# Kernel optimization log

Measured on AMD Instinct MI355X. Metric: run time of the kernel, lower is better.

Reference implementation:

```python
"""Hybrid bidirectional encoder layer with parallel head groups (Hymba-style).

Each layer is a Conformer-style macaron:
  x = x + 1/2 * SwiGLU_1(RMSNorm(x))
  h = RMSNorm(x); p = h @ w_in, whose columns are split into
      [attention q | k | v | hyena v | hyena x1 | hyena x2]
      attention group: GQA (8 q heads, 2 kv heads, head_dim 128), per-head
        RMS-normalised q/k, 2-D axial rotary (row = t // GRID_W, col = t % GRID_W),
        bidirectional softmax attention swept in 128-query blocks
      hyena group: order-2 Hyena, centred width-3 depthwise short conv on
        (v, x1, x2), two-sided implicit long filters (FFN over sinusoidal
        position features times exponential decay, separate fwd/bwd params),
        applied by FFT with zero padding to 2L
  x = x + W_out(concat[RMSNorm_g(attn), RMSNorm_g(hyena)])
  x = x + 1/2 * SwiGLU_2(RMSNorm(x))
followed by a final RMSNorm.
Inputs: x_prompt (BATCH, SEQ, D_MODEL), x_sample (DEC_BATCH, DEC_SEQ, D_MODEL).
Outputs: (y_prompt (BATCH, SEQ, D_MODEL), y_sample (DEC_BATCH, DEC_SEQ, D_MODEL)).
"""
import math
import jax, jax.numpy as jnp
from jax import lax

D_MODEL = 2048
BATCH = 2
SEQ = 4096
DEPTH = 1
DEC_BATCH = 4
DEC_SEQ = 8192

GRID_W = 64
D_ATTN = D_MODEL // 2
D_HYENA = D_MODEL - D_ATTN
HEAD_DIM = 128
N_Q_HEADS = D_ATTN // HEAD_DIM
N_KV_HEADS = 2
Q_PER_KV = N_Q_HEADS // N_KV_HEADS
ROPE_HALF = HEAD_DIM // 2
ROPE_THETA = 10000.0
Q_BLOCK = 128
HYENA_ORDER = 2
SHORT_CONV = 3
FILTER_EMB = 33
FILTER_HIDDEN = 64
DECAY_MIN = -math.log(1e-2) / 1.5
DECAY_MAX = -math.log(1e-2) / 0.3
D_FF = 5632
EPS = 1e-6
D_KV = N_KV_HEADS * HEAD_DIM
D_IN_PROJ = D_ATTN + 2 * D_KV + (HYENA_ORDER + 1) * D_HYENA


def rmsnorm(x, g):
    xf = x.astype(jnp.float32)
    y = xf * lax.rsqrt(jnp.mean(xf * xf, axis=-1, keepdims=True) + EPS)
    return (y * g.astype(jnp.float32)).astype(x.dtype)


def swiglu(h, w13, w2):
    gate, up = jnp.split(h @ w13, 2, axis=-1)
    return (jax.nn.silu(gate) * up) @ w2


def axial_rope_tables(L):
    rows = L // GRID_W
    row = jnp.repeat(jnp.arange(rows, dtype=jnp.float32), GRID_W)
    col = jnp.tile(jnp.arange(GRID_W, dtype=jnp.float32), rows)
    inv = ROPE_THETA ** (-jnp.arange(0, ROPE_HALF, 2, dtype=jnp.float32) / ROPE_HALF)
    ang_r = row[:, None] * inv[None]
    ang_c = col[:, None] * inv[None]
    return jnp.cos(ang_r), jnp.sin(ang_r), jnp.cos(ang_c), jnp.sin(ang_c)


def rotate(x, cos, sin):
    x1, x2 = jnp.split(x, 2, axis=-1)
    c = cos[None, :, None, :]
    s = sin[None, :, None, :]
    return jnp.concatenate([x1 * c - x2 * s, x2 * c + x1 * s], axis=-1)


def apply_axial_rope(x, tabs):
    cr, sr, cc, sc = tabs
    xf = x.astype(jnp.float32)
    out = jnp.concatenate([rotate(xf[..., :ROPE_HALF], cr, sr),
                           rotate(xf[..., ROPE_HALF:], cc, sc)], axis=-1)
    return out.astype(x.dtype)


def block_attention(q, k, v):
    B, L, _, _ = q.shape
    nb = L // Q_BLOCK
    qb = q.reshape(B, nb, Q_BLOCK, N_KV_HEADS, Q_PER_KV, HEAD_DIM).transpose(1, 0, 2, 3, 4, 5)

    def one_block(qi):
        s = jnp.einsum('bqkgd,bskd->bkgqs', qi, k).astype(jnp.float32)
        p = jax.nn.softmax(s, axis=-1).astype(v.dtype)
        return jnp.einsum('bkgqs,bskd->bqkgd', p, v)

    o = lax.map(one_block, qb)
    return o.transpose(1, 0, 2, 3, 4, 5).reshape(B, L, N_Q_HEADS * HEAD_DIM)


def short_conv(x, w, b):
    xp = jnp.pad(x, ((0, 0), (1, 1), (0, 0)))
    return xp[:, :-2] * w[0] + xp[:, 1:-1] * w[1] + xp[:, 2:] * w[2] + b


def hyena_filters(L, w1, b1, w2, b2, w3, freq, decay):
    f32 = jnp.float32
    t01 = jnp.linspace(0.0, 1.0, L, dtype=f32)[:, None]
    bands = (FILTER_EMB - 1) // 2
    fr = jnp.linspace(1e-4, bands - 1, bands, dtype=f32)[None]
    w = 2.0 * math.pi * jnp.arange(L, dtype=f32)[:, None] / L
    feats = jnp.concatenate([t01, jnp.cos(fr * w), -jnp.sin(fr * w)], axis=-1)
    fq = freq.astype(f32)
    h = jnp.sin(fq * (feats @ w1.astype(f32) + b1.astype(f32)))
    h = jnp.sin(fq * (h @ w2.astype(f32) + b2.astype(f32)))
    h = (h @ w3.astype(f32)).reshape(L, 2, HYENA_ORDER, D_HYENA)
    h = h * jnp.exp(-t01[:, :, None, None] * jnp.abs(decay.astype(f32))[None])
    fwd, bwd = h[:, 0], h[:, 1]
    kfull = jnp.concatenate([fwd, jnp.zeros((1, HYENA_ORDER, D_HYENA), f32), bwd[1:][::-1]], axis=0)
    return kfull / jnp.sum(jnp.abs(kfull), axis=0, keepdims=True)


def fftconv(z, kf, d):
    L = z.shape[1]
    zf = z.astype(jnp.float32)
    Z = jnp.fft.rfft(zf, n=2 * L, axis=1)
    K = jnp.fft.rfft(kf, axis=0)
    y = jnp.fft.irfft(Z * K[None], n=2 * L, axis=1)[:, :L]
    return (y + zf * d.astype(jnp.float32)).astype(z.dtype)


def encoder_layer(x, ffn1_norm, ffn1_w13, ffn1_w2, mix_norm, w_in, q_norm, k_norm,
                  conv_w, conv_b, filt_w1, filt_b1, filt_w2, filt_b2, filt_w3, filt_freq,
                  hyena_decay, hyena_bias, group_out_norm, w_out,
                  ffn2_norm, ffn2_w13, ffn2_w2):
    B, L, _ = x.shape
    x = x + 0.5 * swiglu(rmsnorm(x, ffn1_norm), ffn1_w13, ffn1_w2)
    h = rmsnorm(x, mix_norm)
    p = h @ w_in
    q = p[..., :D_ATTN].reshape(B, L, N_Q_HEADS, HEAD_DIM)
    k = p[..., D_ATTN:D_ATTN + D_KV].reshape(B, L, N_KV_HEADS, HEAD_DIM)
    v = p[..., D_ATTN + D_KV:D_ATTN + 2 * D_KV].reshape(B, L, N_KV_HEADS, HEAD_DIM)
    hy = p[..., D_ATTN + 2 * D_KV:]
    tabs = axial_rope_tables(L)
    q = apply_axial_rope(rmsnorm(q, q_norm), tabs) * (HEAD_DIM ** -0.5)
    k = apply_axial_rope(rmsnorm(k, k_norm), tabs)
    attn_out = block_attention(q, k, v)
    hy = short_conv(hy, conv_w, conv_b)
    hv, hx1, hx2 = jnp.split(hy, 3, axis=-1)
    kf = hyena_filters(L, filt_w1, filt_b1, filt_w2, filt_b2, filt_w3, filt_freq, hyena_decay)
    z = hx1 * fftconv(hv, kf[:, 0], hyena_bias[0])
    hyena_out = hx2 * fftconv(z, kf[:, 1], hyena_bias[1])
    merged = jnp.concatenate([rmsnorm(attn_out, group_out_norm[:D_ATTN]),
                              rmsnorm(hyena_out, group_out_norm[D_ATTN:])], axis=-1)
    x = x + merged @ w_out
    x = x + 0.5 * swiglu(rmsnorm(x, ffn2_norm), ffn2_w13, ffn2_w2)
    return x


def setup_inputs(seed: int = 0) -> dict:
    key = jax.random.key(seed)
    ks = jax.random.split(key, 32)
    f32 = jnp.float32

    def nrm(k, shape, scale):
        return jax.random.normal(k, shape, f32) * scale

    def gain(k, shape):
        return 1.0 + 0.02 * jax.random.normal(k, shape, f32)

    rates = jnp.linspace(DECAY_MIN, DECAY_MAX, D_HYENA, dtype=f32)
    return {
        "x_prompt": jax.random.normal(ks[0], (BATCH, SEQ, D_MODEL), f32),
        "x_sample": jax.random.normal(ks[1], (DEC_BATCH, DEC_SEQ, D_MODEL), f32),
        "ffn1_norm": gain(ks[2], (DEPTH, D_MODEL)),
        "ffn1_w13": nrm(ks[3], (DEPTH, D_MODEL, 2 * D_FF), D_MODEL ** -0.5),
        "ffn1_w2": nrm(ks[4], (DEPTH, D_FF, D_MODEL), D_FF ** -0.5),
        "mix_norm": gain(ks[5], (DEPTH, D_MODEL)),
        "w_in": nrm(ks[6], (DEPTH, D_MODEL, D_IN_PROJ), D_MODEL ** -0.5),
        "q_norm": gain(ks[7], (DEPTH, HEAD_DIM)),
        "k_norm": gain(ks[8], (DEPTH, HEAD_DIM)),
        "conv_w": nrm(ks[9], (DEPTH, SHORT_CONV, 3 * D_HYENA), SHORT_CONV ** -0.5),
        "conv_b": nrm(ks[10], (DEPTH, 3 * D_HYENA), 0.02),
        "filt_w1": nrm(ks[11], (DEPTH, FILTER_EMB, FILTER_HIDDEN), FILTER_EMB ** -0.5),
        "filt_b1": nrm(ks[12], (DEPTH, FILTER_HIDDEN), 0.1),
        "filt_w2": nrm(ks[13], (DEPTH, FILTER_HIDDEN, FILTER_HIDDEN), FILTER_HIDDEN ** -0.5),
        "filt_b2": nrm(ks[14], (DEPTH, FILTER_HIDDEN), 0.1),
        "filt_w3": nrm(ks[15], (DEPTH, FILTER_HIDDEN, 2 * HYENA_ORDER * D_HYENA), FILTER_HIDDEN ** -0.5),
        "filt_freq": gain(ks[16], (DEPTH, FILTER_HIDDEN)),
        "hyena_decay": rates[None, None, None, :] * (1.0 + 0.05 * jax.random.normal(ks[17], (DEPTH, 2, HYENA_ORDER, D_HYENA), f32)),
        "hyena_bias": nrm(ks[18], (DEPTH, HYENA_ORDER, D_HYENA), 1.0),
        "group_out_norm": gain(ks[19], (DEPTH, D_MODEL)),
        "w_out": nrm(ks[20], (DEPTH, D_MODEL, D_MODEL), D_MODEL ** -0.5),
        "ffn2_norm": gain(ks[21], (DEPTH, D_MODEL)),
        "ffn2_w13": nrm(ks[22], (DEPTH, D_MODEL, 2 * D_FF), D_MODEL ** -0.5),
        "ffn2_w2": nrm(ks[23], (DEPTH, D_FF, D_MODEL), D_FF ** -0.5),
        "final_norm": gain(ks[24], (D_MODEL,)),
    }


def reference(x_prompt, x_sample, ffn1_norm, ffn1_w13, ffn1_w2, mix_norm, w_in, q_norm, k_norm,
              conv_w, conv_b, filt_w1, filt_b1, filt_w2, filt_b2, filt_w3, filt_freq,
              hyena_decay, hyena_bias, group_out_norm, w_out,
              ffn2_norm, ffn2_w13, ffn2_w2, final_norm):
    def trunk(x):
        for i in range(DEPTH):
            x = encoder_layer(x, ffn1_norm[i], ffn1_w13[i], ffn1_w2[i], mix_norm[i], w_in[i],
                              q_norm[i], k_norm[i], conv_w[i], conv_b[i],
                              filt_w1[i], filt_b1[i], filt_w2[i], filt_b2[i], filt_w3[i], filt_freq[i],
                              hyena_decay[i], hyena_bias[i], group_out_norm[i], w_out[i],
                              ffn2_norm[i], ffn2_w13[i], ffn2_w2[i])
        return rmsnorm(x, final_norm)

    y_prompt = trunk(x_prompt)
    y_sample = trunk(x_sample)
    return (y_prompt, y_sample)
```

## Files before the change

### kernel.hip

```cpp
#include <hip/hip_runtime.h>
#include <hip/hip_bf16.h>
#include <hip/hip_cooperative_groups.h>
#include <cstdio>
#include <cstdint>
#include <cmath>
namespace cg = cooperative_groups;
#ifndef MK_ONE_LAUNCH
#define MK_ONE_LAUNCH 1
#endif
namespace pg8 {
#define PG8_LAS __attribute__((address_space(3)))
typedef unsigned short bf16_t;
typedef short bf16x8 __attribute__((ext_vector_type(8)));
typedef float f32x4 __attribute__((ext_vector_type(4)));
typedef unsigned u32x4 __attribute__((ext_vector_type(4)));
constexpr int BM = 256, BK = 64, HALF = 128, HTB = HALF * BK * 2  , STAGE_BYTES = 8 * HTB, NXCD = 8, WGM = 8;

__host__ __device__ __forceinline__ int lds_byte(int r, int c) { const int st = (r >> 4) * 2 + (c >> 5), rr = r & 15, cc = c & 31, ob = rr * 64 + cc * 2; return st * 1024 + (ob ^ (((ob >> 9) & 1) << 5)); }
__host__ __device__ __forceinline__ void stage_rc(int b, int& R, int& C) { const int st = b / 1024, sb = b % 1024, swz = sb ^ (((sb >> 9) & 1) << 5); R = (st >> 1) * 16 + swz / 64; C = (st & 1) * 32 + (swz % 64) / 2; }
__host__ __device__ __forceinline__ int perm32(int rho) { const int n = rho >> 4, i = rho & 15; return 8 * (i >> 2) + 4 * n + (i & 3); }

struct Unit { int pm, pn; };
struct Gemm { const bf16_t* A; const bf16_t* Bt; int M, N, K; };

// ... 363 lines not shown
using bf16x8 = __attribute__((ext_vector_type(8))) short;
using s16x4  = __attribute__((ext_vector_type(4))) short;
using f32x16 = __attribute__((ext_vector_type(16))) float;
using u32x4  = __attribute__((ext_vector_type(4))) unsigned;
#define KSWZ(row, colB) ((row) * 256 + ((colB) ^ (((row) & 7) << 4)))
#define SBAR() __builtin_amdgcn_sched_barrier(0)
__device__ __forceinline__ int crow(int r, int hi) { return (r & 3) + 8 * (r >> 2) + 4 * hi; }
__device__ __forceinline__ unsigned cvtpk(float lo, float hi) {
  unsigned r; asm volatile("v_cvt_pk_bf16_f32 %0, %1, %2" : "=v"(r) : "v"(lo), "v"(hi)); return r;
}
__device__ __forceinline__ bf16x8 ld8(const bf16* p) { return *reinterpret_cast<const bf16x8*>(p); }
__device__ __forceinline__ void expA(f32x16& p0, const float negb) { p0 = p0 + negb; for (int r = 0; r < 16; ++r) p0[r] = __builtin_amdgcn_exp2f(p0[r]); }
__device__ __forceinline__ void finishSM(f32x16& p0, f32x16& p1, const float negb, float& l_reg, bf16x8& pa0, bf16x8& pa1, bf16x8& pa2, bf16x8& pa3) {
  p1 = p1 + negb; for (int r = 0; r < 16; ++r) p1[r] = __builtin_amdgcn_exp2f(p1[r]);
  float ps = 0; for (int r = 0; r < 16; ++r) ps += p0[r]; for (int r = 0; r < 16; ++r) ps += p1[r];
  l_reg += ps;
#define PK4(P, BASE, OUT) do { unsigned a0 = cvtpk(P[BASE + 0], P[BASE + 1]), a1 = cvtpk(P[BASE + 2], P[BASE + 3]);   \
    unsigned b0 = cvtpk(P[BASE + 4], P[BASE + 5]), b1 = cvtpk(P[BASE + 6], P[BASE + 7]);                              \
    auto r0 = __builtin_amdgcn_permlane32_swap(a0, b0, false, false); auto r1 = __builtin_amdgcn_permlane32_swap(a1, b1, false, false); \
    u32x4 w = {r0[0], r1[0], r0[1], r1[1]}; OUT = *reinterpret_cast<bf16x8*>(&w); } while (0)
  PK4(p0, 0, pa0); PK4(p0, 8, pa1); PK4(p1, 0, pa2); PK4(p1, 8, pa3);
#undef PK4
}
__device__ __forceinline__ void qkt(f32x16& p0, f32x16& p1, const bf16* Ks, const bf16x8* qr, int r32, int hi) {
  p0 = f32x16{}; p1 = f32x16{};
  for (int d0 = 0; d0 < 8; ++d0) { int cb = (d0 * 16 + hi * 8) * 2;
    bf16x8 b0 = *reinterpret_cast<const bf16x8*>((const char*)Ks + KSWZ(r32, cb));
    bf16x8 b1 = *reinterpret_cast<const bf16x8*>((const char*)Ks + KSWZ(32 + r32, cb));
    p0 = __builtin_amdgcn_mfma_f32_32x32x16_bf16(b0, qr[d0], p0, 0, 0, 0);
    p1 = __builtin_amdgcn_mfma_f32_32x32x16_bf16(b1, qr[d0], p1, 0, 0, 0); }
}
__device__ __forceinline__ int v_st(int k, int c) { const int kk = (k & ~0xC) | ((k & 4) << 1) | ((k & 8) >> 1); return ((kk >> 3) * 4 + (c >> 5)) * 512 + ((kk & 7) * 32 + (c & 31)) * 2; }
__device__ __forceinline__ int v_rd_base(int lane) { return ((lane & 3) << 3) | (((lane >> 2) & 3) << 6) | (((lane >> 4) & 1) << 5) | (((lane >> 5) & 1) << 8); }
constexpr int v_rd_off(int d0, int ks, int half) { return d0 * 512 + ks * 4096 + half * 2048; }
template <int OFF> __device__ __forceinline__ s16x4 tr_read(int vb) {
  s16x4 r; asm volatile("ds_read_b64_tr_b16 %0, %1 offset:%2" : "=&v"(r) : "v"(vb), "i"(OFF) : "memory"); return r;
}
template <int D0> __device__ __forceinline__ void pv_one(f32x16& od, int vb, bf16x8 pa0, bf16x8 pa1, bf16x8 pa2, bf16x8 pa3) {
  const s16x4 l0 = tr_read<v_rd_off(D0, 0, 0)>(vb), h0 = tr_read<v_rd_off(D0, 0, 1)>(vb), l1 = tr_read<v_rd_off(D0, 1, 0)>(vb), h1 = tr_read<v_rd_off(D0, 1, 1)>(vb);
  const s16x4 l2 = tr_read<v_rd_off(D0, 2, 0)>(vb), h2 = tr_read<v_rd_off(D0, 2, 1)>(vb), l3 = tr_read<v_rd_off(D0, 3, 0)>(vb), h3 = tr_read<v_rd_off(D0, 3, 1)>(vb);
  asm volatile("s_waitcnt lgkmcnt(0)" ::: "memory"); SBAR();
#define PK(L, H) (bf16x8){L[0], L[1], L[2], L[3], H[0], H[1], H[2], H[3]}
  od = __builtin_amdgcn_mfma_f32_32x32x16_bf16(pa0, PK(l0, h0), od, 0, 0, 0);
  od = __builtin_amdgcn_mfma_f32_32x32x16_bf16(pa1, PK(l1, h1), od, 0, 0, 0);
  od = __builtin_amdgcn_mfma_f32_32x32x16_bf16(pa2, PK(l2, h2), od, 0, 0, 0);
  od = __builtin_amdgcn_mfma_f32_32x32x16_bf16(pa3, PK(l3, h3), od, 0, 0, 0);
#undef PK
}
__device__ __forceinline__ void pv_d0(f32x16* o, int vb, bf16x8 pa0, bf16x8 pa1, bf16x8 pa2, bf16x8 pa3) {
  pv_one<0>(o[0], vb, pa0, pa1, pa2, pa3); pv_one<1>(o[1], vb, pa0, pa1, pa2, pa3); pv_one<2>(o[2], vb, pa0, pa1, pa2, pa3); pv_one<3>(o[3], vb, pa0, pa1, pa2, pa3);
}
__device__ __forceinline__ void attn_dense_body(const bf16* __restrict__ Qb, const bf16* __restrict__ Kh, const bf16* __restrict__ Vh,
                                                bf16* __restrict__ Ob, int seq, char* lds, const float negb) {
  const int tid = threadIdx.x, wid = tid >> 6, lane = tid & 63, r32 = lane & 31, hi = lane >> 5;
  bf16* V_lds = (bf16*)lds; bf16* K_lds = (bf16*)(lds + 2 * SHM_V);
  float* ws = (float*)(lds + 2 * SHM_V + 2 * SHM_K) + wid * 64; float* li_l = ws;
  float l_reg = 0; f32x16 o[4] = {}; bf16x8 qr[8];
  const bf16* Qw = Qb + (long)(wid * QBLK + r32) * LDQ + hi * 8;
#pragma unroll
  for (int d0 = 0; d0 < 8; ++d0) qr[d0] = ld8(Qw + d0 * 16);
  const int sr = tid >> 4, sc = (tid & 15) * 8, vst0 = v_st(sr, sc), vst1 = v_st(32 + sr, sc);
  const int vb0 = (int)(uintptr_t)V_lds + v_rd_base(lane);
  struct { bf16x8 vs0, vs1, ks0, ks1; } sr_[1];
  const unsigned so0 = (unsigned)(sr * LDK + sc);
#define SLOAD(i, k0) do { const unsigned a_ = (unsigned)(k0) * (unsigned)LDK + so0; sr_[i].vs0 = ld8(Kh + (a_ + 256u)); sr_[i].vs1 = ld8(Kh + (a_ + 32u * LDK + 256u)); \
    sr_[i].ks0 = ld8(Kh + a_); sr_[i].ks1 = ld8(Kh + (a_ + 32u * LDK)); } while (0)
#define SWRITE(b, i) do { *(bf16x8*)((char*)V_lds + (b) * SHM_V + vst0) = sr_[i].vs0;          \
    *(bf16x8*)((char*)V_lds + (b) * SHM_V + vst1) = sr_[i].vs1; int kc = sc * 2;               \
    *(bf16x8*)((char*)K_lds + (b) * SHM_K + KSWZ(sr, kc)) = sr_[i].ks0;                       \
    *(bf16x8*)((char*)K_lds + (b) * SHM_K + KSWZ(32 + sr, kc)) = sr_[i].ks1; } while (0)
#define SWAIT() asm volatile("s_waitcnt vmcnt(0)" ::: "memory")
  f32x16 pA0, pA1, pB0, pB1; bf16x8 pa0, pa1, pa2, pa3; const int NT = seq / KVBLK;
  constexpr int SE = 0, SO = 0;
  SLOAD(SE, 0); asm volatile("s_waitcnt vmcnt(0)" ::: "memory"); SWRITE(0, SE); __syncthreads();
  qkt(pA0, pA1, K_lds, qr, r32, hi); expA(pA0, negb);
  SLOAD(SO, KVBLK);
  SWAIT(); SWRITE(1, SO); __syncthreads();
  for (int j = 1; j + 1 < NT; j += 2) {
    SBAR(); qkt(pB0, pB1, (bf16*)((char*)K_lds + SHM_K), qr, r32, hi);
    finishSM(pA0, pA1, negb, l_reg, pa0, pa1, pa2, pa3); SBAR();
    SLOAD(SO, (j + 1) * KVBLK); SBAR();
    pv_d0(o, vb0, pa0, pa1, pa2, pa3); SBAR(); expA(pB0, negb); SBAR();
    __syncthreads(); SWAIT(); SWRITE(0, SE); SBAR();
    __syncthreads();
    SBAR(); qkt(pA0, pA1, K_lds, qr, r32, hi);
    finishSM(pB0, pB1, negb, l_reg, pa0, pa1, pa2, pa3); SBAR();
    SLOAD(SE, (j + 2) * KVBLK); SBAR();
    pv_d0(o, vb0 + (int)SHM_V, pa0, pa1, pa2, pa3); SBAR(); expA(pA0, negb); SBAR();
    __syncthreads(); SWAIT(); SWRITE(1, SO); SBAR();
    __syncthreads();
  }
  SBAR(); qkt(pB0, pB1, (bf16*)((char*)K_lds + SHM_K), qr, r32, hi);
  finishSM(pA0, pA1, negb, l_reg, pa0, pa1, pa2, pa3); SBAR();
  pv_d0(o, vb0, pa0, pa1, pa2, pa3); expA(pB0, negb);
  __syncthreads();
  finishSM(pB0, pB1, negb, l_reg, pa0, pa1, pa2, pa3); SBAR();
  pv_d0(o, vb0 + (int)SHM_V, pa0, pa1, pa2, pa3);
  { auto rr = __builtin_amdgcn_permlane32_swap(__float_as_uint(l_reg), __float_as_uint(l_reg), false, false); l_reg = __uint_as_float(rr[0]) + __uint_as_float(rr[1]); }
  if (hi == 0) li_l[r32] = l_reg; asm volatile("s_waitcnt lgkmcnt(0)" ::: "memory");
  float rli[16];
#pragma unroll
  for (int r = 0; r < 16; ++r) rli[r] = __builtin_amdgcn_rcpf(li_l[crow(r, hi)]);
  bf16* Ow = Ob + (long)(wid * QBLK) * LDO;
#pragma unroll
  for (int r = 0; r < 16; ++r) { int orow = crow(r, hi);
#pragma unroll
    for (int d0 = 0; d0 < 4; d0 += 2) { const unsigned pk = cvtpk(o[d0][r] * rli[r], o[d0 + 1][r] * rli[r]);
      Ow[(long)orow * LDO + d0 * 32 + r32] = (bf16)(pk & 0xffffu); Ow[(long)orow * LDO + (d0 + 1) * 32 + r32] = (bf16)(pk >> 16); } }
  __syncthreads();
#undef SLOAD
#undef SWRITE
#undef SWAIT
}
#undef KSWZ
#undef SBAR
}
#define LAS __attribute__((address_space(3)))
typedef unsigned short bf16_t;
typedef float f32x4 __attribute__((ext_vector_type(4)));
typedef unsigned u32x4v __attribute__((ext_vector_type(4)));
typedef unsigned u32x2v __attribute__((ext_vector_type(2)));
constexpr int NTHR = 512, NWAVES = 8;
constexpr int M_P = 8192, M_S = 32768, M_ALL = 40960, L_P = 4096, L_S = 8192;
constexpr int DM = 2048, DFF = 5632, NIN = 4608, NQKV = 1536, NHY = 3072, DH = 1024;
constexpr float EPS = 1e-6f;
constexpr size_t MiB = 1u << 20;
constexpr size_t WS_W13A = 2 * MiB, WS_W2A = 46 * MiB, WS_WIN = 68 * MiB, WS_WOUT = 86 * MiB, WS_W13B = 94 * MiB, WS_W2B = 138 * MiB;
constexpr size_t WS_XN = 160 * MiB, WS_ACT = 320 * MiB;
constexpr size_t WS_QKV = WS_ACT, WS_HYT = WS_ACT + 120 * MiB, WS_HYO = WS_ACT + 360 * MiB;
constexpr size_t WS_H2S = 760 * MiB, WS_H2P = 762 * MiB, WS_KSP = 764 * MiB, WS_FTS = 844 * MiB, WS_H2B = 972 * MiB, WS_W3T = 978 * MiB, WS_XN2 = 844 * MiB, WS_END = 1004 * MiB;
constexpr size_t WS_PCNT = 65536, WS_PART = 262144;
constexpr size_t WS_FTP = 2 * MiB;
constexpr int FFT_XBYTES = (16384 + 16384 / 16) * 8;
constexpr int LDS_COEF = FFT_XBYTES, LDS_RED = LDS_COEF + 1024, LDS_BYTES = 147456;
static_assert(LDS_RED + 256 <= LDS_BYTES, "lds map");

struct Args {
    const float* in[25]; float* out; unsigned char* ws; int ph_lo, ph_hi;
};

__device__ __forceinline__ float bf2f(bf16_t v) { return __uint_as_float((unsigned)v << 16); }
__device__ __forceinline__ unsigned f2bf(float f) { unsigned u = __float_as_uint(f); return (u + 0x7fffu + ((u >> 16) & 1u)) >> 16; }
__device__ __forceinline__ unsigned pk2(float lo, float hi) { return f2bf(lo) | (f2bf(hi) << 16); }
__device__ __forceinline__ float wave_sum(float v) {
#pragma unroll
    for (int o = 1; o < 64; o <<= 1) v += __shfl_xor(v, o);
    return v;
}
__device__ __forceinline__ float sin2pi(float turns) { return __builtin_amdgcn_sinf(turns); }
__device__ __forceinline__ float cos2pi(float turns) { return __builtin_amdgcn_cosf(turns); }
#define LDS_WAIT() asm volatile("s_waitcnt lgkmcnt(0)" ::: "memory")

__device__ __forceinline__ void transpose_item(const float* W, int K, int N, bf16_t* WT, int k0, int n0, int drow0, LAS float* scr, int lane, int dstride = 1) {
    float v[32]; const float* p = W + (size_t)(k0 + (lane >> 5)) * N + n0 + (lane & 31); const size_t rs2 = (size_t)2 * N;
#pragma unroll
    for (int i = 0; i < 32; ++i) v[i] = __builtin_nontemporal_load(p + i * rs2);
    LAS float* sp = scr + (lane >> 5) * 33 + (lane & 31);
#pragma unroll
    for (int i = 0; i < 32; ++i) sp[i * 66] = v[i];
    LDS_WAIT(); asm volatile("" ::: "memory");
    const int c = lane & 7;
#pragma unroll
    for (int j = 0; j < 4; ++j) { const int n = (lane >> 3) + 8 * j; const LAS float* s = scr + (8 * c) * 33 + n;
        u32x4v o; o.x = pk2(s[0 * 33], s[1 * 33]); o.y = pk2(s[2 * 33], s[3 * 33]); o.z = pk2(s[4 * 33], s[5 * 33]); o.w = pk2(s[6 * 33], s[7 * 33]);
        *(u32x4v*)(WT + (size_t)(drow0 + dstride * n) * K + k0 + 8 * c) = o; }
    LDS_WAIT(); asm volatile("" ::: "memory");
}
__device__ __forceinline__ int swiglu_row(int n0) { return n0 < DFF ? (n0 / 128) * 256 + (n0 % 128) : ((n0 - DFF) / 128) * 256 + 128 + ((n0 - DFF) % 128); }

__device__ __forceinline__ void rms_row_bf16(const float* xrow, const float* g, bf16_t* orow, int lane) {
    const f32x4* xr = (const f32x4*)xrow + lane; const f32x4* gr = (const f32x4*)g + lane;
    f32x4 v[8]; float s = 0.f;
#pragma unroll
    for (int j = 0; j < 8; ++j) { v[j] = __builtin_nontemporal_load(xr + 64 * j);        s += (v[j].x * v[j].x + v[j].y * v[j].y) + (v[j].z * v[j].z + v[j].w * v[j].w); }
    const float rstd = 1.0f / sqrtf(wave_sum(s) * (1.f / DM) + EPS);
    unsigned long long* o8 = (unsigned long long*)orow + lane;
#pragma unroll
    for (int j = 0; j < 8; ++j) { const f32x4 gg = gr[64 * j];
        o8[64 * j] = (unsigned long long)pk2(v[j].x * rstd * gg.x, v[j].y * rstd * gg.y) | ((unsigned long long)pk2(v[j].z * rstd * gg.z, v[j].w * rstd * gg.w) << 32); }
}
__device__ __forceinline__ void rms_row_f32(float* xrow, const float* g, int lane) {
    f32x4* xr = (f32x4*)xrow + lane; const f32x4* gr = (const f32x4*)g + lane;
    f32x4 v[8]; float s = 0.f;
#pragma unroll
    for (int j = 0; j < 8; ++j) { v[j] = xr[64 * j]; s += (v[j].x * v[j].x + v[j].y * v[j].y) + (v[j].z * v[j].z + v[j].w * v[j].w); }
    const float rstd = 1.0f / sqrtf(wave_sum(s) * (1.f / DM) + EPS);
#pragma unroll
    for (int j = 0; j < 8; ++j) { const f32x4 gg = gr[64 * j]; xr[64 * j] = v[j] * rstd * gg; }
}

__device__ __forceinline__ void h2_row(int L, int t, bf16_t* H2Brow, const float* w1, const float* b1, const float* w2, const float* b2, const float* fq, int lane) {
    float feat = 0.f;
    if (lane == 0) feat = (float)t / (float)(L - 1);
    else if (lane <= 32) { const int j = (lane - 1) & 15; const float fr = 1e-4f + (float)j * ((15.0f - 1e-4f) / 15.0f); const float turns = fr * (float)t / (float)L;
        feat = (lane <= 16) ? cos2pi(turns) : -sin2pi(turns); }
    const float fql = fq[lane];
    float a = b1[lane];
    for (int i = 0; i < 33; ++i) a += __shfl(feat, i) * w1[i * 64 + lane];
    const float h1 = sin2pi(fql * a * 0.15915494309189535f);
    float b = b2[lane];
    for (int k = 0; k < 64; ++k) b += __shfl(h1, k) * w2[k * 64 + lane];
    H2Brow[lane] = (bf16_t)f2bf(sin2pi(fql * b * 0.15915494309189535f));
    H2Brow[64 + lane] = 0; H2Brow[128 + lane] = 0; H2Brow[192 + lane] = 0;
}

__device__ __forceinline__ void qk_row(bf16_t* row, int t, const float* qn, const float* kn, int lane) {
    const int i = lane & 31, half = lane >> 5; const int e0 = half * 64 + i, e1 = e0 + 32;
    const float inv = __builtin_amdgcn_exp2f(-(float)i * (13.287712379549449f / 32.0f));
    const float pos = half ? (float)(t & 63) : (float)(t >> 6);
    const float turns = pos * inv * 0.15915494309189535f; const float c = cos2pi(turns), s = sin2pi(turns);
    const float gq0 = qn[e0], gq1 = qn[e1], gk0 = kn[e0], gk1 = kn[e1];
#pragma unroll
    for (int hh = 0; hh < 10; ++hh) { bf16_t* p = row + hh * 128;
        float x0 = bf2f(p[e0]), x1 = bf2f(p[e1]);
        const float rstd = 1.0f / sqrtf(wave_sum(x0 * x0 + x1 * x1) * (1.f / 128.f) + EPS);
        x0 *= rstd * (hh < 8 ? gq0 : gk0); x1 *= rstd * (hh < 8 ? gq1 : gk1);
        const float qs = hh < 8 ? 0.12751743082459868f : 1.0f;
        p[e0] = (bf16_t)f2bf((x0 * c - x1 * s) * qs); p[e1] = (bf16_t)f2bf((x1 * c + x0 * s) * qs); }
}
typedef float cf __attribute__((ext_vector_type(2)));
__device__ __forceinline__ cf cmul(cf a, cf b) {
    cf d;
    asm("v_pk_mul_f32 %0, %1, %2 op_sel:[0,0] op_sel_hi:[0,1]" : "=v"(d) : "v"(a), "v"(b));
    asm("v_pk_fma_f32 %0, %1, %2, %0 op_sel:[1,1,0] op_sel_hi:[1,0,1] neg_lo:[0,1,0]" : "+v"(d) : "v"(a), "v"(b));
    return d;
}
__device__ __forceinline__ cf twid(float turns, bool inv) {
    const float c = cos2pi(turns), s = sin2pi(turns);
    cf w = inv ? cf{c, s} : cf{c, -s};
    asm volatile("s_nop 1" : "+v"(w));
    return w;
}
__device__ __forceinline__ int fphys(int i) { return i + ((i >> 5) << 1); }
typedef float f32x2v __attribute__((ext_vector_type(2)));
__device__ __forceinline__ cf xld(const LAS cf* X, int i) { const f32x2v v = *(const LAS f32x2v*)(X + fphys(i)); return {v.x, v.y}; }
__device__ __forceinline__ void xst(LAS cf* X, int i, cf v) { *(LAS f32x2v*)(X + fphys(i)) = (f32x2v){v.x, v.y}; }
template <bool INV> __device__ __forceinline__ void bfly4(cf& a0, cf& a1, cf& a2, cf& a3) {
    const cf t0 = a0 + a2, t1 = a0 - a2, t2 = a1 + a3, t3 = a1 - a3;
    const cf mi3 = INV ? cf{-t3.y, t3.x} : cf{t3.y, -t3.x};
    a0 = t0 + t2; a2 = t0 - t2; a1 = t1 + mi3; a3 = t1 - mi3;
}
template <bool INV> __device__ __forceinline__ cf w16c(float c, float s) { return INV ? cf{c, -s} : cf{c, s}; }
template <bool INV> __device__ __forceinline__ void dft16(cf (&a)[16]) {
#pragma unroll
    for (int n0 = 0; n0 < 4; ++n0) bfly4<INV>(a[n0], a[n0 + 4], a[n0 + 8], a[n0 + 12]);
    const float C1 = 0.92387953251128674f, S1 = 0.38268343236508977f, R2 = 0.70710678118654752f;
    a[1 + 4]  = cmul(a[1 + 4],  w16c<INV>(C1, -S1));
    a[1 + 8]  = cmul(a[1 + 8],  w16c<INV>(R2, -R2));
    a[1 + 12] = cmul(a[1 + 12], w16c<INV>(S1, -C1));
    a[2 + 4]  = cmul(a[2 + 4],  w16c<INV>(R2, -R2));
    a[2 + 8]  = cmul(a[2 + 8],  w16c<INV>(0.f, -1.f));
    a[2 + 12] = cmul(a[2 + 12], w16c<INV>(-R2, -R2));
    a[3 + 4]  = cmul(a[3 + 4],  w16c<INV>(S1, -C1));
    a[3 + 8]  = cmul(a[3 + 8],  w16c<INV>(-R2, -R2));
    a[3 + 12] = cmul(a[3 + 12], w16c<INV>(-C1, S1));
#pragma unroll
    for (int k0 = 0; k0 < 4; ++k0) bfly4<INV>(a[4 * k0], a[4 * k0 + 1], a[4 * k0 + 2], a[4 * k0 + 3]);
}
#define O16(k) (4 * ((k) & 3) + ((k) >> 2))
template <int S, bool INV> __device__ __forceinline__ void stage16(LAS cf* X, const int N) {
    constexpr int q = S / 16; const int G = N >> 4;
    static_assert(q == 16 || q % 32 == 0, "stage16: q is 16 or a multiple of 32");
    int tid_ = threadIdx.x; asm volatile("" : "+v"(tid_));
#pragma unroll 1
    for (int g = tid_; g < G; g += NTHR) {
        const int blk = g / q, j = g % q;
        LAS f32x2v* pb = (LAS f32x2v*)X + (fphys(blk * S) + (q == 16 ? j : fphys(j)));
#define POFF(i) (q == 16 ? (16 * (i) + 2 * ((i) >> 1)) : (i) * (q + 2 * (q / 32)))
        cf a[16];
#pragma unroll
        for (int i = 0; i < 16; ++i) { const f32x2v v = pb[POFF(i)]; a[i] = cf{v.x, v.y}; }
        cf w[16];
        {
            w[1] = twid((float)j * (1.0f / (float)S), INV);
            w[2] = cmul(w[1], w[1]); w[3] = cmul(w[2], w[1]); w[4] = cmul(w[2], w[2]); w[5] = cmul(w[4], w[1]); w[6] = cmul(w[3], w[3]); w[7] = cmul(w[4], w[3]); w[8] = cmul(w[4], w[4]);
#pragma unroll
            for (int k = 9; k < 16; ++k) w[k] = cmul(w[8], w[k - 8]);
        }
        if constexpr (INV) {
#pragma unroll
            for (int k = 1; k < 16; ++k) a[k] = cmul(a[k], w[k]);
            dft16<true>(a);
#pragma unroll
            for (int n = 0; n < 16; ++n) pb[POFF(n)] = (f32x2v){a[O16(n)].x, a[O16(n)].y};
        } else {
            dft16<false>(a);
#pragma unroll
            for (int k = 0; k < 16; ++k) { cf o = a[O16(k)]; if (k > 0) o = cmul(o, w[k]); pb[POFF(k)] = (f32x2v){o.x, o.y}; }
        }
#undef POFF
    }
}
template <int R0, bool INV> __device__ __forceinline__ void stage_r0(LAS cf* X, const int N) {
    const int q = N / R0;
    int tid_ = threadIdx.x; asm volatile("" : "+v"(tid_));
#pragma unroll 1
    for (int j = tid_; j < q; j += NTHR) {
        const cf w1 = twid((float)j / (float)N, INV);
        if constexpr (R0 == 4) {
            cf a0 = xld(X, j), a1 = xld(X, j + q), a2 = xld(X, j + 2 * q), a3 = xld(X, j + 3 * q);
            const cf w2 = cmul(w1, w1), w3 = cmul(w2, w1);
            if constexpr (INV) { a1 = cmul(a1, w1); a2 = cmul(a2, w2); a3 = cmul(a3, w3); bfly4<true>(a0, a1, a2, a3); }
            else { bfly4<false>(a0, a1, a2, a3); a1 = cmul(a1, w1); a2 = cmul(a2, w2); a3 = cmul(a3, w3); }
            xst(X, j, a0); xst(X, j + q, a1); xst(X, j + 2 * q, a2); xst(X, j + 3 * q, a3);
        } else {
            cf a0 = xld(X, j), a1 = xld(X, j + q);
            if constexpr (INV) { a1 = cmul(a1, w1); xst(X, j, a0 + a1); xst(X, j + q, a0 - a1); }
            else { xst(X, j, a0 + a1); xst(X, j + q, cmul(a0 - a1, w1)); }
        }
    }
}
__device__ __forceinline__ void stage16_last_store(const LAS cf* X, const int N, f32x4* Kst) {
// ... 158 lines not shown
        r0_fwd_store<R0>(X, N, j0, vr, vi); }
    fft_mid_chain(X, N, K0, sc0);
    {   f32x4 yr[NL][2], yi[NL][2]; r0_inv_load<R0>(X, N, j0, yr, yi);
#pragma unroll
        for (int n = 0; n < NL; ++n) { const int t0 = j0 + n * 4096; f32x4 va[2], vb[2], xa[2], xb[2];
            conv8(hyT, ov + mA, t0, L, wv0, wv1, wv2, bv, va); conv8(hyT, ov + mB, t0, L, wv0, wv1, wv2, bv, vb);
            conv8(hyT, oa + mA, t0, L, wa0, wa1, wa2, ba, xa); conv8(hyT, oa + mB, t0, L, wa0, wa1, wa2, ba, xb);
#pragma unroll
            for (int q4 = 0; q4 < 2; ++q4) { yr[n][q4] = xa[q4] * (yr[n][q4] + va[q4] * d0); yi[n][q4] = xb[q4] * (yi[n][q4] + vb[q4] * d0); }
#pragma unroll
            for (int e = 0; e < 8; e += 2) ZS[(unsigned)((t0 + e) >> 1)] = (f32x4){VEL(yr[n], e), VEL(yi[n], e), VEL(yr[n], e + 1), VEL(yi[n], e + 1)}; }
        r0_fwd_store<R0>(X, N, j0, yr, yi); }
    fft_mid_chain(X, N, K1, sc1);
    {   f32x4 yr[NL][2], yi[NL][2]; r0_inv_load<R0>(X, N, j0, yr, yi);
#pragma unroll
        for (int n = 0; n < NL; ++n) { const int t0 = j0 + n * 4096; f32x4 xa[2], xb[2];
            conv8(hyT, ob + mA, t0, L, wb0, wb1, wb2, bb, xa); conv8(hyT, ob + mB, t0, L, wb0, wb1, wb2, bb, xb);
            u32x4v oA, oB;
#pragma unroll
            for (int e = 0; e < 8; e += 2) { const f32x4 z = ZS[(unsigned)((t0 + e) >> 1)];
                oA[e >> 1] = pk2(VEL(xa, e) * (VEL(yr[n], e) + z.x * d1), VEL(xa, e + 1) * (VEL(yr[n], e + 1) + z.z * d1));
                oB[e >> 1] = pk2(VEL(xb, e) * (VEL(yi[n], e) + z.y * d1), VEL(xb, e + 1) * (VEL(yi[n], e + 1) + z.w * d1)); }
            *(u32x4v*)(hyo + (ov + mA + (unsigned)t0)) = oA; *(u32x4v*)(hyo + (ov + mB + (unsigned)t0)) = oB; } }
}
__device__ __forceinline__ void hyena_item(const int L, int c, int m_base, int nb, const float* FT, const HyParams& P, float* Kf, LAS unsigned char* lds) {
    const int N = 2 * L;
    LAS cf* X = (LAS cf*)lds; LAS float* coef = (LAS float*)(lds + LDS_COEF); LAS float* red = (LAS float*)(lds + LDS_RED);
    int tid = threadIdx.x; asm volatile("" : "+v"(tid));
    f32x4* K0 = (f32x4*)Kf; f32x4* K1 = (f32x4*)Kf + 8192; float* k1s = (float*)K1; f32x4* ZS = (f32x4*)Kf + 16384;
    __syncthreads();
    float s0 = 0.f, s1 = 0.f;
    const unsigned r00 = (unsigned)c * (unsigned)L, r01 = (unsigned)(1024 + c) * (unsigned)L, r10 = (unsigned)(2048 + c) * (unsigned)L, r11 = (unsigned)(3072 + c) * (unsigned)L;
#pragma unroll 2
    for (int j = 0; j < (L >> 11); ++j) { const int t0 = 4 * (tid + NTHR * j);
        const f32x4 fw0 = *(const f32x4*)(FT + (r00 + (unsigned)t0)), fw1 = *(const f32x4*)(FT + (r01 + (unsigned)t0));
        const f32x4 bw0 = *(const f32x4*)(FT + (r10 + (unsigned)t0)), bw1 = *(const f32x4*)(FT + (r11 + (unsigned)t0));
#pragma unroll
        for (int e = 0; e < 4; ++e) { const int t = t0 + e;
            s0 += fabsf(fw0[e]) + (t > 0 ? fabsf(bw0[e]) : 0.f); s1 += fabsf(fw1[e]) + (t > 0 ? fabsf(bw1[e]) : 0.f);
            if (t > 0) xst(X, N - t, cf{bw0[e], bw1[e]}); }
        *(LAS f32x4*)(X + fphys(t0)) = (f32x4){fw0[0], fw1[0], fw0[1], fw1[1]}; *(LAS f32x4*)(X + fphys(t0 + 2)) = (f32x4){fw0[2], fw1[2], fw0[3], fw1[3]}; }
    if (tid == 0) xst(X, L, cf{0.f, 0.f});
    s0 = block_sum(s0, red); s1 = block_sum(s1, red);
    const float sc0 = 1.0f / (s0 * (float)N), sc1 = 1.0f / (s1 * (float)N);
    __syncthreads();
    fft_fwd_head(X, N);
    stage16_last_inplace(X, N);
    __syncthreads();
    split_store(X, N, K0, K1);
    __syncthreads();
    const float wv0 = P.conv_w[c], wv1 = P.conv_w[NHY + c], wv2 = P.conv_w[2 * NHY + c], bv = P.conv_b[c];
    const float wa0 = P.conv_w[DH + c], wa1 = P.conv_w[NHY + DH + c], wa2 = P.conv_w[2 * NHY + DH + c], ba = P.conv_b[DH + c];
    const float wb0 = P.conv_w[2 * DH + c], wb1 = P.conv_w[NHY + 2 * DH + c], wb2 = P.conv_w[2 * NHY + 2 * DH + c], bb = P.conv_b[2 * DH + c];
    const float d0 = P.hbias[c], d1 = P.hbias[DH + c];
    const bf16_t* hyT = P.hyT; bf16_t* hyo = P.hyo;
    const unsigned ov = (unsigned)c * (unsigned)M_ALL, oa = (unsigned)(DH + c) * (unsigned)M_ALL, ob = (unsigned)(2 * DH + c) * (unsigned)M_ALL;
#pragma unroll 1
    for (int pr = 0; pr < nb / 2; ++pr) {
        const unsigned mA = (unsigned)(m_base + (2 * pr) * L), mB = mA + (unsigned)L;
        if (N == 16384) hy_pair<4>(X, N, L, tid, mA, mB, hyT, hyo, ov, oa, ob, K0, K1, ZS, sc0, sc1, d0, d1, wv0, wv1, wv2, bv, wa0, wa1, wa2, ba, wb0, wb1, wb2, bb);
        else hy_pair<2>(X, N, L, tid, mA, mB, hyT, hyo, ov, oa, ob, K0, K1, ZS, sc0, sc1, d0, d1, wv0, wv1, wv2, bv, wa0, wa1, wa2, ba, wb0, wb1, wb2, bb);
    }
}
constexpr int N_PHASES = 13;
__global__ void __launch_bounds__(NTHR, 2) fwd_kernel(Args args) {
    extern __shared__ __attribute__((aligned(16))) unsigned char lds_raw[];
    LAS unsigned char* lds = (LAS unsigned char*)lds_raw;
    const int tid = threadIdx.x, lane = tid & 63, wave = __builtin_amdgcn_readfirstlane(tid >> 6);
    const int G = gridDim.x, bx = blockIdx.x;
    const int vcu = (G % 8 == 0) ? (bx % 8) * (G / 8) + bx / 8 : bx;
    const int gw = vcu * NWAVES + wave, NGW = G * NWAVES;
    unsigned char* ws = args.ws;
    const float* x_p = args.in[0]; const float* x_s = args.in[1];
    const float* ffn1_norm = args.in[2]; const float* ffn1_w13 = args.in[3]; const float* ffn1_w2 = args.in[4];
    const float* mix_norm = args.in[5]; const float* w_in = args.in[6]; const float* q_norm = args.in[7]; const float* k_norm = args.in[8];
    const float* conv_w = args.in[9]; const float* conv_b = args.in[10];
    const float* filt_w1 = args.in[11]; const float* filt_b1 = args.in[12]; const float* filt_w2 = args.in[13]; const float* filt_b2 = args.in[14];
    const float* filt_w3 = args.in[15]; const float* filt_freq = args.in[16]; const float* hy_decay = args.in[17]; const float* hy_bias = args.in[18];
    const float* gon = args.in[19]; const float* w_out = args.in[20];
    const float* ffn2_norm = args.in[21]; const float* ffn2_w13 = args.in[22]; const float* ffn2_w2 = args.in[23]; const float* final_norm = args.in[24];
    float* out = args.out;
    bf16_t* W13A = (bf16_t*)(ws + WS_W13A); bf16_t* W2A = (bf16_t*)(ws + WS_W2A); bf16_t* WIN = (bf16_t*)(ws + WS_WIN); bf16_t* WOUT = (bf16_t*)(ws + WS_WOUT);
    bf16_t* W13B = (bf16_t*)(ws + WS_W13B); bf16_t* W2B = (bf16_t*)(ws + WS_W2B);
    bf16_t* XN = (bf16_t*)(ws + WS_XN); bf16_t* ACT = (bf16_t*)(ws + WS_ACT);
    bf16_t* QKV = (bf16_t*)(ws + WS_QKV); bf16_t* HYT = (bf16_t*)(ws + WS_HYT); bf16_t* HYO = (bf16_t*)(ws + WS_HYO);
    bf16_t* XN2 = (bf16_t*)(ws + WS_XN2);
    float* FTS = (float*)(ws + WS_FTS); float* FTP = (float*)(ws + WS_FTP); bf16_t* H2B = (bf16_t*)(ws + WS_H2B); bf16_t* W3T = (bf16_t*)(ws + WS_W3T);
    float* KSP = (float*)(ws + WS_KSP) + (size_t)bx * (2 * (2 * 16384 + 8192));
    const int lo = args.ph_lo, hi = args.ph_hi;
#ifndef PH_MASK
#define PH_MASK 0x1fff
#endif
#ifndef DUP_MASK
#define DUP_MASK 0
#endif
#define REP(k) for (int rep_ = 0; rep_ < 1 + ((DUP_MASK >> (k)) & 1); ++rep_)
#define IN(k) (((PH_MASK >> (k)) & 1) && lo <= (k) && (k) < hi)
#if MK_ONE_LAUNCH
#define SEAM(k) do { if (IN(k) && IN((k) + 1)) { cg::this_grid().sync(); } } while (0)
#else
#define SEAM(k) do { } while (0)
#endif

    if (IN(0)) REP(0) {
        LAS float* scr = (LAS float*)(lds + wave * 16384);
        constexpr int I13 = (DM / 64) * (2 * DFF / 32), I2 = (DFF / 64) * (DM / 32), IIN = (DM / 64) * (NIN / 32), IOUT = (DM / 64) * (DM / 32);
        constexpr int NITEMS = 2 * I13 + 2 * I2 + IIN + IOUT;
        for (int it = gw; it < NITEMS; it += NGW) {
            int r = it;
            if (r < 2 * I13) { const bool b = r >= I13; if (b) r -= I13; const int nblk = 2 * DFF / 32, kb = r / nblk, nb = r % nblk;
                transpose_item(b ? ffn2_w13 : ffn1_w13, DM, 2 * DFF, b ? W13B : W13A, 64 * kb, 32 * nb, swiglu_row(32 * nb), scr, lane); continue; }
            r -= 2 * I13;
            if (r < 2 * I2) { const bool b = r >= I2; if (b) r -= I2; const int nblk = DM / 32, kb = r / nblk, nb = r % nblk;
                transpose_item(b ? ffn2_w2 : ffn1_w2, DFF, DM, b ? W2B : W2A, 64 * kb, 32 * nb, 32 * nb, scr, lane); continue; }
            r -= 2 * I2;
            if (r < IIN) { const int nblk = NIN / 32, kb = r / nblk, nb = r % nblk; const int n0 = 32 * nb;
                if (n0 < 1280) { const int hh = n0 >> 7, d0 = n0 & 127; transpose_item(w_in, DM, NIN, WIN, 64 * kb, n0, hh * 128 + (d0 & 64) + ((d0 & 63) >> 5), scr, lane, 2); }
                else transpose_item(w_in, DM, NIN, WIN, 64 * kb, n0, n0, scr, lane);
                continue; }
            r -= IIN;
            { const int nblk = DM / 32, kb = r / nblk, nb = r % nblk; transpose_item(w_out, DM, DM, WOUT, 64 * kb, 32 * nb, 32 * nb, scr, lane); }
        }
        for (int m = gw; m < M_ALL; m += NGW) rms_row_bf16(m < M_P ? x_p + (size_t)m * DM : x_s + (size_t)(m - M_P) * DM, ffn1_norm, XN + (size_t)m * DM, lane);
        for (int i = vcu * NTHR + tid; i < 3 * 160 * 64; i += G * NTHR) ((unsigned*)(ws + WS_PCNT))[i] = 0u;
        for (int t = gw; t < L_S + L_P; t += NGW) h2_row(t < L_S ? L_S : L_P, t < L_S ? t : t - L_S, H2B + (size_t)t * 256, filt_w1, filt_b1, filt_w2, filt_b2, filt_freq, lane);
        for (int i = vcu * NTHR + tid; i < 4096 * 256; i += G * NTHR) { const int j = i >> 8, k = i & 255; W3T[i] = k < 64 ? (bf16_t)f2bf(filt_w3[(size_t)k * 4096 + j]) : (bf16_t)0; }
    }
    SEAM(0);
    if (IN(1)) REP(1) {
        pg8::Gemm g{XN, W13A, M_ALL, 2 * DFF, DM}; pg8::StaticOrder S; S.init(M_ALL, 2 * DFF, G, bx);
        pg8::EpiSwiGLU E{ACT, DFF};
        pg8::gemm_phase<pg8::EpiSwiGLU, pg8::StaticOrder, true, true>(lds, g, S, E);
    }
    SEAM(1);
    float* PART = (float*)(ws + WS_PART); unsigned* PCNT = (unsigned*)(ws + WS_PCNT);
    if (IN(2)) {
        { pg8::Gemm g{ACT, W2A, M_ALL, DM, DFF}; pg8::PanelOrder S{bx};
            pg8::EpiRmsX E{x_p, x_s, M_P, out, XN, DM, 0.5f, mix_norm, PART, PCNT + 160 * 64, lds + LDS_COEF};
            pg8::gemm_phase<pg8::EpiRmsX, pg8::PanelOrder, true, true>(lds, g, S, E); }
    }
    SEAM(2);
    if (IN(3)) { pg8::Gemm g{W3T, H2B, 4096, L_S + L_P, 256}; pg8::StaticOrder S; S.init(4096, L_S + L_P, G, bx);
        pg8::EpiFilt E{FTS, FTP, hy_decay};
        pg8::gemm_phase<pg8::EpiFilt, pg8::StaticOrder, true, true>(lds, g, S, E); }
    if (IN(4)) {
        { pg8::Gemm g{XN, WIN, M_ALL, NQKV, DM}; pg8::StaticOrder S; S.init(M_ALL, NQKV, G, bx);
          pg8::EpiQKV E{QKV, NQKV, q_norm, k_norm, lds + 131072};
          pg8::gemm_phase<pg8::EpiQKV, pg8::StaticOrder, true, true>(lds, g, S, E); }
        { pg8::Gemm g{WIN + (size_t)NQKV * DM, XN, NHY, M_ALL, DM}; pg8::StaticOrder S; S.init(NHY, M_ALL, G, bx);
          pg8::EpiBf16 E{HYT, M_ALL};
          pg8::gemm_phase<pg8::EpiBf16, pg8::StaticOrder, true, true>(lds, g, S, E); }
    }
    SEAM(4);
    if (IN(5)) {
        HyParams P{conv_w, conv_b, filt_w3, hy_decay, hy_bias, HYT, HYO};
        REP(5)
#pragma unroll 1
        for (int it = vcu; it < 2 * DH; it += G) { const bool smp = it < DH;
            hyena_item(smp ? L_S : L_P, smp ? it : it - DH, smp ? M_P : 0, smp ? 4 : 2, smp ? FTS : FTP, P, KSP, lds); }
    }
    if (IN(6)) REP(6) {
        __syncthreads();
        float mq = fmaxf(fabsf(q_norm[lane]), fabsf(q_norm[lane + 64])), mk = fmaxf(fabsf(k_norm[lane]), fabsf(k_norm[lane + 64]));
#pragma unroll
        for (int o_ = 1; o_ < 64; o_ <<= 1) { mq = fmaxf(mq, __shfl_xor(mq, o_)); mk = fmaxf(mk, __shfl_xor(mk, o_)); }
        const float negb = fmaxf(-16.65f * mq * mk, -60.0f);
#pragma unroll 1
        for (int uu = vcu; uu < 1280; uu += G) { const bool smp = uu < 1024; const int u = smp ? uu : uu - 1024;
            const int qb = smp ? (u & 31) : (u & 15), h = smp ? ((u >> 5) & 7) : ((u >> 4) & 7), b = smp ? (u >> 8) : (u >> 7);
            const int Ls = smp ? L_S : L_P; const unsigned r0 = smp ? (unsigned)(M_P + b * L_S) : (unsigned)(b * L_P);
            const bf16_t* kvb = QKV + (size_t)r0 * NQKV + 1024 + (h >> 2) * 128;
            attn::attn_dense_body(QKV + (size_t)(r0 + qb * 256) * NQKV + h * 128, kvb, kvb + 256, XN + (size_t)(r0 + qb * 256) * DM + h * 128, Ls, (char*)lds_raw, negb); }
    }
    SEAM(6);
    if (IN(7)) {
        for (int m = gw; m < M_ALL; m += NGW) { bf16_t* row = XN + (size_t)m * DM;
            u32x4v v0 = *((const u32x4v*)row + lane), v1 = *((const u32x4v*)row + 64 + lane); float s = 0.f; float f[16];
#pragma unroll
            for (int j = 0; j < 4; ++j) { f[2 * j] = __uint_as_float(v0[j] << 16); f[2 * j + 1] = __uint_as_float(v0[j] & 0xffff0000u); f[8 + 2 * j] = __uint_as_float(v1[j] << 16); f[8 + 2 * j + 1] = __uint_as_float(v1[j] & 0xffff0000u); }
#pragma unroll
            for (int j = 0; j < 16; ++j) s += f[j] * f[j];
            const float rstd = 1.0f / sqrtf(wave_sum(s) * (1.f / DH) + EPS);
            const float* g0 = gon + 8 * lane; const float* g1 = gon + 512 + 8 * lane;
#pragma unroll
            for (int j = 0; j < 4; ++j) { v0[j] = pk2(f[2 * j] * rstd * g0[2 * j], f[2 * j + 1] * rstd * g0[2 * j + 1]); v1[j] = pk2(f[8 + 2 * j] * rstd * g1[2 * j], f[8 + 2 * j + 1] * rstd * g1[2 * j + 1]); }
            *((u32x4v*)row + lane) = v0; *((u32x4v*)row + 64 + lane) = v1; }
        LAS unsigned* T = (LAS unsigned*)lds;
        for (int tile = vcu; tile < M_ALL / 64; tile += G) { const int m0 = tile * 64;
            __syncthreads();
            for (int i = 0; i < 16; ++i) { const int c = (tid >> 3) + 64 * i, ch = tid & 7; const u32x4v v = *(const u32x4v*)(HYO + (size_t)c * M_ALL + m0 + ch * 8);
                LAS unsigned* d = T + c * 33 + ch * 4; d[0] = v.x; d[1] = v.y; d[2] = v.z; d[3] = v.w; }
            __syncthreads();
            for (int tk = wave * 8; tk < wave * 8 + 8; ++tk) { float f[16]; float s = 0.f;
#pragma unroll
                for (int j = 0; j < 16; ++j) { const unsigned w = T[(lane + 64 * j) * 33 + (tk >> 1)]; f[j] = (tk & 1) ? __uint_as_float(w & 0xffff0000u) : __uint_as_float(w << 16); s += f[j] * f[j]; }
                const float rstd = 1.0f / sqrtf(wave_sum(s) * (1.f / DH) + EPS);
                bf16_t* orow = XN + (size_t)(m0 + tk) * DM + DH;
#pragma unroll
                for (int j = 0; j < 16; ++j) orow[lane + 64 * j] = (bf16_t)f2bf(f[j] * rstd * gon[DH + lane + 64 * j]); }
        }
    }
    SEAM(7);
    if (IN(8)) {
        { pg8::Gemm g{XN, WOUT, M_ALL, DM, DM}; pg8::PanelOrder S{bx};
            pg8::EpiRmsX E{out, out, 0, out, XN2, DM, 1.0f, ffn2_norm, PART, PCNT + 2 * 160 * 64, lds + LDS_COEF};
            pg8::gemm_phase<pg8::EpiRmsX, pg8::PanelOrder, true, true>(lds, g, S, E); }
    }
    SEAM(8);
    if (IN(10)) {
        pg8::Gemm g{XN2, W13B, M_ALL, 2 * DFF, DM}; pg8::StaticOrder S; S.init(M_ALL, 2 * DFF, G, bx);
        pg8::EpiSwiGLU E{ACT, DFF};
        pg8::gemm_phase<pg8::EpiSwiGLU, pg8::StaticOrder, true, true>(lds, g, S, E);
    }
    SEAM(10);
    if (IN(11)) {
        pg8::Gemm g{ACT, W2B, M_ALL, DM, DFF}; pg8::PanelOrder S{bx};
        pg8::EpiRmsFinal E{out, out, DM, 0.5f, final_norm, PART, PCNT, lds + LDS_COEF};
        pg8::gemm_phase<pg8::EpiRmsFinal, pg8::PanelOrder, true, true>(lds, g, S, E);
    }
#undef IN
#undef SEAM
}

extern "C" void kernel_launch(void* const* d_in, const int* in_sizes, int n_in, void* d_out, int out_size, void* d_ws, size_t ws_size, hipStream_t stream) {
    static int grid = 0;
    if (grid == 0) {
        if (n_in != 25 || out_size != M_ALL * DM || ws_size < WS_END) { fprintf(stderr, "kernel_launch: unexpected shapes n_in %d out %d ws %zu\n", n_in, out_size, ws_size); grid = -1; return; }
        int dev = 0, cus = 0, per_cu = 0;
        hipGetDevice(&dev); hipDeviceGetAttribute(&cus, hipDeviceAttributeMultiprocessorCount, dev);
        if (hipFuncSetAttribute((const void*)fwd_kernel, hipFuncAttributeMaxDynamicSharedMemorySize, LDS_BYTES) != hipSuccess) { fprintf(stderr, "kernel_launch: hipFuncSetAttribute failed\n"); grid = -1; return; }
        if (hipOccupancyMaxActiveBlocksPerMultiprocessor(&per_cu, (const void*)fwd_kernel, NTHR, LDS_BYTES) != hipSuccess || per_cu < 1) { fprintf(stderr, "kernel_launch: occupancy query says %d\n", per_cu); per_cu = 1; }
        (void)hipGetLastError();
        grid = cus * 1;
        if (grid != 256) { fprintf(stderr, "kernel_launch: this kernel is built for a 256-CU device (got %d CUs); nothing launched\n", cus); grid = -1; return; }
        fprintf(stderr, "kernel_launch: grid %d (cus %d, per_cu %d)\n", grid, cus, per_cu);
    }
    if (grid < 0) return;
    Args a{};
    for (int i = 0; i < 25; ++i) a.in[i] = (const float*)d_in[i];
    a.out = (float*)d_out; a.ws = (unsigned char*)d_ws;
#if MK_ONE_LAUNCH
    a.ph_lo = 0; a.ph_hi = N_PHASES;
    void* kargs[] = {&a};
    hipError_t e = hipLaunchCooperativeKernel((const void*)fwd_kernel, dim3(grid), dim3(NTHR), kargs, LDS_BYTES, stream);
    if (e != hipSuccess) fprintf(stderr, "kernel_launch: cooperative launch failed: %s (grid %d)\n", hipGetErrorString(e), grid);
#else
    for (int p = 0; p < N_PHASES; ++p) { a.ph_lo = p; a.ph_hi = p + 1;
        hipLaunchKernelGGL(fwd_kernel, dim3(grid), dim3(NTHR), LDS_BYTES, stream, a);
        const hipError_t le = hipPeekAtLastError(); if (le != hipSuccess) { fprintf(stderr, "kernel_launch: launch %d failed: %s\n", p, hipGetErrorName(le)); break; } }
#endif
}
```

Before: 8.358 ms.

## Stagger attention and hyena phases across workgroups and simplify weight transpose load

Result: no change. 8.299 ms, median of 3 (-0.7%).

```diff
diff --git a/kernel.hip b/kernel.hip
--- a/kernel.hip
+++ b/kernel.hip
@@ -539,12 +539,8 @@
 #define LDS_WAIT() asm volatile("s_waitcnt lgkmcnt(0)" ::: "memory")
 
 __device__ __forceinline__ void transpose_item(const float* W, int K, int N, bf16_t* WT, int k0, int n0, int drow0, LAS float* scr, int lane, int dstride = 1) {
-    float v[32]; const float* p = W + (size_t)(k0 + (lane >> 5)) * N + n0 + (lane & 31); const size_t rs2 = (size_t)2 * N;
-#pragma unroll
-    for (int i = 0; i < 32; ++i) v[i] = __builtin_nontemporal_load(p + i * rs2);
-    LAS float* sp = scr + (lane >> 5) * 33 + (lane & 31);
-#pragma unroll
-    for (int i = 0; i < 32; ++i) sp[i * 66] = v[i];
+#pragma unroll 8
+    for (int i = 0; i < 32; ++i) { const int kk = 2 * i + (lane >> 5); scr[kk * 33 + (lane & 31)] = __builtin_nontemporal_load(W + (size_t)(k0 + kk) * N + n0 + (lane & 31)); }
     LDS_WAIT(); asm volatile("" ::: "memory");
     const int c = lane & 7;
 #pragma unroll
@@ -1009,26 +1005,28 @@
           pg8::gemm_phase<pg8::EpiBf16, pg8::StaticOrder, true, true>(lds, g, S, E); }
     }
     SEAM(4);
+#define ATTN_ALL_UNITS() do { __syncthreads(); \
+          \
+        float mq = fmaxf(fabsf(q_norm[lane]), fabsf(q_norm[lane + 64])), mk = fmaxf(fabsf(k_norm[lane]), fabsf(k_norm[lane + 64])); \
+        _Pragma("unroll") for (int o_ = 1; o_ < 64; o_ <<= 1) { mq = fmaxf(mq, __shfl_xor(mq, o_)); mk = fmaxf(mk, __shfl_xor(mk, o_)); } \
+        const float negb = fmaxf(-16.65f * mq * mk, -60.0f); \
+          \
+        _Pragma("unroll 1") for (int uu = vcu; uu < 1280; uu += G) { const bool smp = uu < 1024; const int u = smp ? uu : uu - 1024; \
+            const int qb = smp ? (u & 31) : (u & 15), h = smp ? ((u >> 5) & 7) : ((u >> 4) & 7), b = smp ? (u >> 8) : (u >> 7); \
+            const int Ls = smp ? L_S : L_P; const unsigned r0 = smp ? (unsigned)(M_P + b * L_S) : (unsigned)(b * L_P); \
+            const bf16_t* kvb = QKV + (size_t)r0 * NQKV + 1024 + (h >> 2) * 128; \
+            attn::attn_dense_body(QKV + (size_t)(r0 + qb * 256) * NQKV + h * 128, kvb, kvb + 256, XN + (size_t)(r0 + qb * 256) * DM + h * 128, Ls, (char*)lds_raw, negb); } } while (0)
+    const bool attn_first = (vcu & 1) != 0;
+    if (IN(6) && attn_first) ATTN_ALL_UNITS();
     if (IN(5)) {
         HyParams P{conv_w, conv_b, filt_w3, hy_decay, hy_bias, HYT, HYO};
-        REP(5)
+        __syncthreads();
 #pragma unroll 1
         for (int it = vcu; it < 2 * DH; it += G) { const bool smp = it < DH;
             hyena_item(smp ? L_S : L_P, smp ? it : it - DH, smp ? M_P : 0, smp ? 4 : 2, smp ? FTS : FTP, P, KSP, lds); }
     }
-    if (IN(6)) REP(6) {
-        __syncthreads();
-        float mq = fmaxf(fabsf(q_norm[lane]), fabsf(q_norm[lane + 64])), mk = fmaxf(fabsf(k_norm[lane]), fabsf(k_norm[lane + 64]));
-#pragma unroll
-        for (int o_ = 1; o_ < 64; o_ <<= 1) { mq = fmaxf(mq, __shfl_xor(mq, o_)); mk = fmaxf(mk, __shfl_xor(mk, o_)); }
-        const float negb = fmaxf(-16.65f * mq * mk, -60.0f);
-#pragma unroll 1
-        for (int uu = vcu; uu < 1280; uu += G) { const bool smp = uu < 1024; const int u = smp ? uu : uu - 1024;
-            const int qb = smp ? (u & 31) : (u & 15), h = smp ? ((u >> 5) & 7) : ((u >> 4) & 7), b = smp ? (u >> 8) : (u >> 7);
-            const int Ls = smp ? L_S : L_P; const unsigned r0 = smp ? (unsigned)(M_P + b * L_S) : (unsigned)(b * L_P);
-            const bf16_t* kvb = QKV + (size_t)r0 * NQKV + 1024 + (h >> 2) * 128;
-            attn::attn_dense_body(QKV + (size_t)(r0 + qb * 256) * NQKV + h * 128, kvb, kvb + 256, XN + (size_t)(r0 + qb * 256) * DM + h * 128, Ls, (char*)lds_raw, negb); }
-    }
+    if (IN(6) && !attn_first) ATTN_ALL_UNITS();
+#undef ATTN_ALL_UNITS
     SEAM(6);
     if (IN(7)) {
         for (int m = gw; m < M_ALL; m += NGW) { bf16_t* row = XN + (size_t)m * DM;
```
